# Performance work log

Hardware: AMD Instinct MI355X
Metric: run time of the kernel (lower is better)

The kernel has to match this reference:

```python
"""Hybrid interleaved decoder trunk: 2 post-norm (DeepNorm) layers alternating
forgetting attention (FoX) and a causal multi-scale pooling mixer, each branch
widened Mamba-style with a SiLU gate path, with 16 Hymba-style meta tokens
prepended before the first layer and dropped at the end.

Inputs:
  x            (BATCH, SEQ, D_MODEL) float32
  meta_tokens  (N_META, D_MODEL)
  fox_w_in     (D_MODEL, 4*ATTN_WIDTH + N_HEADS)  columns: q | k | v | gate z | forget logits
  fox_b_f      (N_HEADS,)
  fox_w_out    (ATTN_WIDTH, D_MODEL)
  ln0_g, ln0_b (D_MODEL,)
  pool_w_in    (D_MODEL, 2*POOL_WIDTH)            columns: u | gate z
  pool_w_grp   (N_POOL_GROUPS, POOL_GROUP, POOL_GROUP)
  pool_scale   (POOL_WIDTH,)
  pool_w_out   (POOL_WIDTH, D_MODEL)
  ln1_g, ln1_b (D_MODEL,)
Output: (BATCH, SEQ, D_MODEL)
"""
import jax, jax.numpy as jnp
from jax import lax

D_MODEL = 2048
BATCH = 4
SEQ = 4096
DEPTH = 2

N_META = 16
N_MIXERS = 2
N_HEADS = 16
HEAD_DIM = D_MODEL // N_HEADS
ATTN_WIDTH = N_HEADS * HEAD_DIM
FOX_IN_COLS = 4 * ATTN_WIDTH + N_HEADS
Q_BLOCK = 128
POOL_WINDOWS = (2, 4, 8, 16)
N_POOL_GROUPS = len(POOL_WINDOWS)
POOL_WIDTH = D_MODEL
POOL_GROUP = POOL_WIDTH // N_POOL_GROUPS
POOL_IN_COLS = 2 * POOL_WIDTH
ALPHA = (2.0 * DEPTH) ** 0.25
BETA = (8.0 * DEPTH) ** -0.25
LN_EPS = 1e-5


def layer_norm(x, g, b):
    xf = x.astype(jnp.float32)
    mu = jnp.mean(xf, axis=-1, keepdims=True)
    var = jnp.mean(jnp.square(xf - mu), axis=-1, keepdims=True)
    y = (xf - mu) * lax.rsqrt(var + LN_EPS)
    return (y * g.astype(jnp.float32) + b.astype(jnp.float32)).astype(x.dtype)


def _fox_attend(q_blk, c_q, q_pos, k, v, c_k, k_pos):
    s = jnp.einsum('bhqd,bhkd->bhqk', q_blk, k).astype(jnp.float32) * (HEAD_DIM ** -0.5)
    s = s + c_q[..., :, None] - c_k[..., None, :]
    mask = k_pos[None, :] <= q_pos[:, None]
    s = jnp.where(mask[None, None], s, -jnp.inf)
    p = jax.nn.softmax(s, axis=-1)
    return jnp.einsum('bhqk,bhkd->bhqd', p.astype(v.dtype), v)


def fox_mixer(h, w_in, b_f, w_out):
    B, L, _ = h.shape
    proj = h @ w_in
    q, k, v, z, f = jnp.split(proj, [ATTN_WIDTH, 2 * ATTN_WIDTH, 3 * ATTN_WIDTH, 4 * ATTN_WIDTH], axis=-1)
    to_heads = lambda t: t.reshape(B, L, N_HEADS, HEAD_DIM).transpose(0, 2, 1, 3)
    q, k, v = to_heads(q), to_heads(k), to_heads(v)
    log_f = jax.nn.log_sigmoid(f.astype(jnp.float32) + b_f.astype(jnp.float32))
    c = jnp.cumsum(log_f, axis=1).transpose(0, 2, 1)
    k_pos = jnp.arange(L)
    o_meta = _fox_attend(q[:, :, :N_META], c[:, :, :N_META], k_pos[:N_META],
                         k[:, :, :N_META], v[:, :, :N_META], c[:, :, :N_META], k_pos[:N_META])
    n_blk = (L - N_META) // Q_BLOCK
    q_r = q[:, :, N_META:].reshape(B, N_HEADS, n_blk, Q_BLOCK, HEAD_DIM).transpose(2, 0, 1, 3, 4)
    c_r = c[:, :, N_META:].reshape(B, N_HEADS, n_blk, Q_BLOCK).transpose(2, 0, 1, 3)

    def block(args):
        q_blk, c_blk, idx = args
        q_pos = N_META + idx * Q_BLOCK + jnp.arange(Q_BLOCK)
        return _fox_attend(q_blk, c_blk, q_pos, k, v, c, k_pos)

    o_r = lax.map(block, (q_r, c_r, jnp.arange(n_blk)))
    o_r = o_r.transpose(1, 2, 0, 3, 4).reshape(B, N_HEADS, n_blk * Q_BLOCK, HEAD_DIM)
    o = jnp.concatenate([o_meta, o_r], axis=2).transpose(0, 2, 1, 3).reshape(B, L, ATTN_WIDTH)
    return (o * jax.nn.silu(z)) @ w_out


def pool_mixer(h, w_in, w_grp, scale, w_out):
    B, L, _ = h.shape
    proj = h @ w_in
    u, z = jnp.split(proj, [POOL_WIDTH], axis=-1)
    uf = u.astype(jnp.float32).reshape(B, L, N_POOL_GROUPS, POOL_GROUP)
    t1 = jnp.arange(1, L + 1, dtype=jnp.float32)
    outs = []
    for g, w in enumerate(POOL_WINDOWS):
        ug = uf[:, :, g]
        cs = jnp.pad(jnp.cumsum(ug, axis=1), ((0, 0), (w, 0), (0, 0)))
        win_sum = cs[:, w:] - cs[:, :L]
        cnt = jnp.minimum(t1, float(w))[None, :, None]
        outs.append(win_sum / cnt - ug)
    d = jnp.stack(outs, axis=2)
    d = jnp.einsum('blgc,gce->blge', d, w_grp.astype(jnp.float32)).reshape(B, L, POOL_WIDTH)
    d = (d * scale.astype(jnp.float32)).astype(z.dtype)
    return (d * jax.nn.silu(z)) @ w_out


def setup_inputs(seed: int = 0) -> dict:
    key = jax.random.key(seed)
    ks = jax.random.split(key, 14)
    n = jax.random.normal
    f32 = jnp.float32
    return {
        "x": n(ks[0], (BATCH, SEQ, D_MODEL), f32),
        "meta_tokens": n(ks[1], (N_META, D_MODEL), f32),
        "fox_w_in": n(ks[2], (D_MODEL, FOX_IN_COLS), f32) * D_MODEL ** -0.5,
        "fox_b_f": 2.0 + 0.5 * n(ks[3], (N_HEADS,), f32),
        "fox_w_out": n(ks[4], (ATTN_WIDTH, D_MODEL), f32) * ATTN_WIDTH ** -0.5 * BETA,
        "ln0_g": 1.0 + 0.02 * n(ks[5], (D_MODEL,), f32),
        "ln0_b": 0.02 * n(ks[6], (D_MODEL,), f32),
        "pool_w_in": n(ks[7], (D_MODEL, POOL_IN_COLS), f32) * D_MODEL ** -0.5,
        "pool_w_grp": n(ks[8], (N_POOL_GROUPS, POOL_GROUP, POOL_GROUP), f32) * POOL_GROUP ** -0.5,
        "pool_scale": 1.0 + 0.1 * n(ks[9], (POOL_WIDTH,), f32),
        "pool_w_out": n(ks[10], (POOL_WIDTH, D_MODEL), f32) * POOL_WIDTH ** -0.5 * BETA,
        "ln1_g": 1.0 + 0.02 * n(ks[11], (D_MODEL,), f32),
        "ln1_b": 0.02 * n(ks[12], (D_MODEL,), f32),
    }


def reference(x, meta_tokens, fox_w_in, fox_b_f, fox_w_out, ln0_g, ln0_b,
              pool_w_in, pool_w_grp, pool_scale, pool_w_out, ln1_g, ln1_b):
    B = x.shape[0]
    meta = jnp.broadcast_to(meta_tokens[None].astype(x.dtype), (B, N_META, D_MODEL))
    h = jnp.concatenate([meta, x], axis=1)
    norms = ((ln0_g, ln0_b), (ln1_g, ln1_b))
    for i in range(DEPTH):
        if i % N_MIXERS == 0:
            y = fox_mixer(h, fox_w_in, fox_b_f, fox_w_out)
        else:
            y = pool_mixer(h, pool_w_in, pool_w_grp, pool_scale, pool_w_out)
        g, b = norms[i]
        h = layer_norm(ALPHA * h + y, g, b)
    return h[:, N_META:]
```

## Files before the change

### kernel.hip

```cpp
#include <hip/hip_runtime.h>
#include <hip/hip_cooperative_groups.h>
#include <cstdio>
#include <cstdint>
namespace cg = cooperative_groups;

#ifndef MK_N_LAUNCHES
#define MK_N_LAUNCHES 1
#endif

#define LAS __attribute__((address_space(3)))
typedef unsigned short bf16_t;
typedef short bf16x8 __attribute__((ext_vector_type(8)));
typedef short s16x4 __attribute__((ext_vector_type(4)));
typedef float f32x4 __attribute__((ext_vector_type(4)));
typedef float f32x2 __attribute__((ext_vector_type(2)));
typedef float f32x16 __attribute__((ext_vector_type(16)));
typedef unsigned u32x4 __attribute__((ext_vector_type(4)));
typedef unsigned u32x2 __attribute__((ext_vector_type(2)));

constexpr int DM = 2048, NB = 4, SEQ = 4096, NMETA = 16, NH = 16, HD = 128;
constexpr int M = NB * SEQ;
constexpr int LTOT = SEQ + NMETA;
constexpr int SKV = SEQ + 64;
constexpr int N1 = 8192, N1F = 8208;
constexpr float ALPHA = 1.4142135623730951f;
constexpr float LN_EPS = 1e-5f;
constexpr float ATT_SCALE = 0.08838834764831845f;

constexpr size_t MiB = 1u << 20;
constexpr size_t WS_LOGF = 1 * MiB;
constexpr size_t WS_MB = 3 * MiB;
constexpr size_t WS_PM = 3 * MiB + 256 * 1024;
constexpr size_t WS_GM = 4 * MiB;
constexpr size_t WS_T0M = 4 * MiB + 64 * 1024;
constexpr size_t WS_H1MB = 4 * MiB + 192 * 1024;
constexpr size_t WS_UM = 4 * MiB + 256 * 1024;
constexpr size_t WS_STATS = 5 * MiB;
constexpr size_t WS_W1T = 8 * MiB;
constexpr size_t WS_WOT = 41 * MiB;
constexpr size_t WS_WPT = 49 * MiB;
constexpr size_t WS_WGT = 65 * MiB;
constexpr size_t WS_WO2T = 67 * MiB;
constexpr size_t WS_H0B = 76 * MiB;
constexpr size_t WS_Q = 140 * MiB;
constexpr size_t WS_K = 204 * MiB;
constexpr size_t WS_V = 269 * MiB;
constexpr size_t WS_Z = 334 * MiB;
constexpr size_t WS_END = 398 * MiB;

constexpr int LDS_BYTES = 135168;

__device__ __forceinline__ unsigned cvt_pk_bf16(float lo, float hi) { unsigned r; asm volatile("v_cvt_pk_bf16_f32 %0, %1, %2" : "=v"(r) : "v"(lo), "v"(hi)); return r; }
__device__ __forceinline__ float bf2f(unsigned short v) { return __uint_as_float((unsigned)v << 16); }
__device__ __forceinline__ float bflo(unsigned w) { return __uint_as_float(w << 16); }
__device__ __forceinline__ float bfhi(unsigned w) { return __uint_as_float(w & 0xffff0000u); }
__device__ __forceinline__ float silu_f(float z) { return z * __builtin_amdgcn_rcpf(1.0f + __expf(-z)); }
__device__ __forceinline__ float logsig_f(float x) { return fminf(x, 0.f) - log1pf(expf(-fabsf(x))); }
__device__ __forceinline__ float wave_sum(float v) {
#pragma unroll
    for (int o = 1; o < 64; o <<= 1) v += __shfl_xor(v, o);
    return v;
}
#define LDS_WAIT() asm volatile("s_waitcnt lgkmcnt(0)" ::: "memory")

namespace pg8 {
constexpr int BM = 256, BK = 64, HALF = 128, HTB = HALF * BK * 2, STAGE_BYTES = 8 * HTB, NXCD = 8, WGM = 8;
__host__ __device__ __forceinline__ int lds_byte(int r, int c) { const int st = (r >> 4) * 2 + (c >> 5), rr = r & 15, cc = c & 31, ob = rr * 64 + cc * 2; return st * 1024 + (ob ^ (((ob >> 9) & 1) << 5)); }
__host__ __device__ __forceinline__ void stage_rc(int b, int& R, int& C) { const int st = b / 1024, sb = b % 1024, swz = sb ^ (((sb >> 9) & 1) << 5); R = (st >> 1) * 16 + swz / 64; C = (st & 1) * 32 + (swz % 64) / 2; }
__host__ __device__ __forceinline__ int perm32(int rho) { const int n = rho >> 4, i = rho & 15; return 8 * (i >> 2) + 4 * n + (i & 3); }

struct Unit { int pm, pn; };
struct Gemm { const bf16_t* A; const bf16_t* Bt; int lda, ldb, K, grp; };

struct StaticOrder {
    int nM, nN, nwg, G, c;
    __host__ __device__ void init(int M_, int N_, int G_, int c_) { nM = M_ / BM; nN = N_ / BM; nwg = nM * nN; G = G_; c = c_; }
    __host__ __device__ bool next(int i, Unit& u) const {
        const long L = (long)i * G + c; if (L >= nwg) return false;
        int wgid = (int)L; { const int q = nwg / NXCD, r = nwg % NXCD, xcd = wgid % NXCD, off = wgid / NXCD; wgid = (xcd < r ? xcd * (q + 1) : r * (q + 1) + (xcd - r) * q) + off; }
        const int nig = WGM * nN, gid = wgid / nig, fm = gid * WGM, gsz = (nM - fm) < WGM ? (nM - fm) : WGM;
        u.pm = fm + ((wgid % nig) % gsz); u.pn = (wgid % nig) / gsz; return true;
    }
};

template <class Epi, class Sched, bool ALIGN_EPI>
__device__ __forceinline__ void gemm_phase(LAS unsigned char* lds, const Gemm g, const Sched& S, const Epi& E) {
    const int tid = threadIdx.x, wid = __builtin_amdgcn_readfirstlane(tid >> 6), lane = tid & 63, wr = wid >> 2, wc = wid & 3, fr = lane & 15, fq = lane >> 4;
    const int K = g.K, nt = K / BK;
    unsigned voffA[2], voffB[2];
#pragma unroll
    for (int i = 0; i < 2; ++i) { int R, C; stage_rc(tid * 16 + i * 8192, R, C); const int Rb = Epi::PERM ? ((R & ~31) + perm32(R & 31)) : R;
        voffA[i] = (unsigned)(R * g.lda + C) * 2u; voffB[i] = (unsigned)(Rb * g.ldb + C) * 2u; }
    const size_t kstep = (size_t)(BK * 2);
    const size_t hA = (size_t)HALF * g.lda * 2, hB = (size_t)HALF * g.ldb * 2;
    const unsigned ldsw = (unsigned)wid * 1024u;
    const int aoff = lds_byte(wr * 64 + fr, fq * 8), boff = lds_byte(wc * 32 + fr, fq * 8);
#define PG8_SA(b, h) (((b) * 2 + (h)) * HTB)
#define PG8_SB(b, h) ((4 + (b) * 2 + (h)) * HTB)
#define PG8_STAGE(bufoff, gbase, voff) do { _Pragma("unroll") for (int _i = 0; _i < 2; ++_i) \
        __builtin_amdgcn_global_load_lds((const unsigned*)((const char*)(gbase) + (voff)[_i]), (LAS unsigned*)(lds + (bufoff) + ldsw + _i * 8192), 16, 0, 0); } while (0)
#define PG8_LDA(dst, b, h) do { _Pragma("unroll") for (int m = 0; m < 4; ++m) _Pragma("unroll") for (int k = 0; k < 2; ++k) dst[m][k] = *(const LAS bf16x8*)(lds + PG8_SA(b, h) + aoff + m * 2048 + k * 1024); } while (0)
#define PG8_LDB(dst, b, h) do { _Pragma("unroll") for (int n = 0; n < 2; ++n) _Pragma("unroll") for (int k = 0; k < 2; ++k) dst[n][k] = *(const LAS bf16x8*)(lds + PG8_SB(b, h) + boff + n * 2048 + k * 1024); } while (0)
#define PG8_MMA(ai, bj, At, Bt) do { __builtin_amdgcn_s_setprio(1); _Pragma("unroll") for (int m = 0; m < 4; ++m) _Pragma("unroll") for (int n = 0; n < 2; ++n) _Pragma("unroll") for (int k = 0; k < 2; ++k) \
        acc[ai][bj][m][n] = __builtin_amdgcn_mfma_f32_16x16x32_bf16(Bt[n][k], At[m][k], acc[ai][bj][m][n], 0, 0, 0); __builtin_amdgcn_s_setprio(0); } while (0)
#define PG8_WAIT_V(n) asm volatile("s_waitcnt vmcnt(" #n ")" ::: "memory")
#define PG8_WAIT_L(n) asm volatile("s_waitcnt lgkmcnt(" #n ")" ::: "memory")
#define PG8_BAR __builtin_amdgcn_s_barrier()
#define PG8_SCHED __builtin_amdgcn_sched_barrier(0)
#define PG8_UA(u) ((const char*)g.A + (size_t)(u).pm * 2 * hA + (g.grp ? (size_t)((u).pn / g.grp) * (size_t)K * 2 : (size_t)0))
#define PG8_UB(u) ((const char*)g.Bt + (size_t)(u).pn * 2 * hB)
    Unit cur, nxt; int ui = 0;
    if (!S.next(0, cur)) return;
    f32x4 acc[2][2][4][2];
#pragma unroll
    for (int a = 0; a < 2; ++a)
#pragma unroll
        for (int b = 0; b < 2; ++b)
#pragma unroll
            for (int m = 0; m < 4; ++m)
#pragma unroll
                for (int n = 0; n < 2; ++n) acc[a][b][m][n] = (f32x4){0.f, 0.f, 0.f, 0.f};
    bf16x8 At[4][2], B0[2][2], B1[2][2];
    const char* cA = PG8_UA(cur); const char* cB = PG8_UB(cur);
    PG8_STAGE(PG8_SB(0, 0), cB, voffB); PG8_STAGE(PG8_SB(0, 1), cB + hB, voffB); PG8_STAGE(PG8_SA(0, 0), cA, voffA); PG8_STAGE(PG8_SA(0, 1), cA + hA, voffA);
    if (wr == 1) PG8_BAR;
    PG8_WAIT_V(2); PG8_BAR;
    PG8_STAGE(PG8_SB(1, 0), cB + kstep, voffB); PG8_STAGE(PG8_SA(1, 0), cA + kstep, voffA); PG8_STAGE(PG8_SB(1, 1), cB + hB + kstep, voffB);
    PG8_WAIT_V(6); PG8_BAR;
    for (;;) {
        const bool has_next = S.next(ui + 1, nxt);
        const char* nA = has_next ? PG8_UA(nxt) : cA; const char* nB = has_next ? PG8_UB(nxt) : cB;
        for (int t = 0; t < nt; t += 2) {
            const bool last = (t == nt - 2);
            const char* a1 = cA + (size_t)(t + 1) * kstep;
            const char* a2 = last ? nA : cA + (size_t)(t + 2) * kstep; const char* b2 = last ? nB : cB + (size_t)(t + 2) * kstep;
            const char* a3 = a2 + kstep; const char* b3 = b2 + kstep;
            PG8_LDB(B0, 0, 0); PG8_LDB(B1, 0, 1); PG8_SCHED; PG8_LDA(At, 0, 0); PG8_STAGE(PG8_SA(1, 1), a1 + hA, voffA);
            PG8_WAIT_V(8); PG8_WAIT_L(0); PG8_BAR; PG8_MMA(0, 0, At, B0); PG8_MMA(0, 1, At, B1); PG8_BAR; PG8_SCHED;
            PG8_LDA(At, 0, 1); PG8_STAGE(PG8_SB(0, 0), b2, voffB); PG8_STAGE(PG8_SB(0, 1), b2 + hB, voffB); PG8_STAGE(PG8_SA(0, 0), a2, voffA);
            PG8_WAIT_V(8); PG8_WAIT_L(0); PG8_BAR; PG8_MMA(1, 0, At, B0); PG8_MMA(1, 1, At, B1); PG8_BAR; PG8_SCHED;
            PG8_LDB(B0, 1, 0); PG8_LDB(B1, 1, 1); PG8_SCHED; PG8_LDA(At, 1, 0); PG8_STAGE(PG8_SA(0, 1), a2 + hA, voffA);
            PG8_WAIT_V(8); PG8_WAIT_L(0); PG8_BAR; PG8_MMA(0, 0, At, B0); PG8_MMA(0, 1, At, B1); PG8_BAR; PG8_SCHED;
            PG8_LDA(At, 1, 1); PG8_STAGE(PG8_SB(1, 0), b3, voffB); PG8_STAGE(PG8_SB(1, 1), b3 + hB, voffB); PG8_STAGE(PG8_SA(1, 0), a3, voffA);
            PG8_WAIT_V(8); PG8_WAIT_L(0); PG8_BAR; PG8_MMA(1, 0, At, B0); PG8_MMA(1, 1, At, B1); PG8_BAR; PG8_SCHED;
        }
        if constexpr (ALIGN_EPI) { if (wr == 0) PG8_BAR; }
        E(acc, cur, wr, wc, fr, fq);
        if (!has_next) break;
#pragma unroll
        for (int a = 0; a < 2; ++a)
#pragma unroll
            for (int b = 0; b < 2; ++b)
#pragma unroll
                for (int m = 0; m < 4; ++m)
#pragma unroll
                    for (int n = 0; n < 2; ++n) acc[a][b][m][n] = (f32x4){0.f, 0.f, 0.f, 0.f};
        cur = nxt; cA = nA; cB = nB; ++ui;
        if constexpr (ALIGN_EPI) { if (wr == 1) PG8_BAR; }
    }
    PG8_WAIT_V(0);
    if constexpr (!ALIGN_EPI) { if (wr == 0) PG8_BAR; }
    PG8_BAR;
// ... 235 lines not shown
}
__device__ __forceinline__ void block(const BlockRef& cur, const BlockRef& nxt, char* lds, Seam& S, const bf16_t* __restrict__ Zg, bf16_t* __restrict__ G) {
    const int tid = threadIdx.x, wid = __builtin_amdgcn_readfirstlane(tid >> 6), lane = tid & 63, r32 = lane & 31, hi = lane >> 5;
    const int NT = (cur.P0 + QB - 1) / KVBLK + 1;
    const int qlo = cur.P0 + wid * QBLK, qm = qlo + r32 - 4 * hi;
    char* V_lds = lds; char* K_lds = lds + 2 * SHM_V;
    float* ws = (float*)(lds + OFF_WS) + wid * 64; float* li_l = ws; float* al_l = ws + 32;
    const float* nbk = (const float*)(lds + OFF_NBK);
    float m_reg = -1e30f, l_reg = 0; f32x16 o[4] = {};
    const int sr = tid >> 4, sc = (tid & 15) * 8, vst0 = v_st(sr, sc), vst1 = v_st(32 + sr, sc), kws = KSWZ(sr, sc * 2);
    const int vb0 = (int)(uintptr_t)V_lds + v_rd_base(lane);
    const bf16_t* Kh = cur.K;
    const unsigned rowoff = (unsigned)(sr * D + sc) * 2u, qoff = (unsigned)((wid * QBLK + r32) * D + hi * 8) * 2u;
#define RESC(a) do { if (__any((a) < 1.f)) { if (hi == 0) al_l[r32] = (a); asm volatile("s_waitcnt lgkmcnt(0)" ::: "memory");              \
                     _Pragma("unroll") for (int d_ = 0; d_ < 4; ++d_) _Pragma("unroll") for (int r = 0; r < 16; ++r) o[d_][r] *= al_l[crow(r, hi)]; } } while (0)
#define KBASE(t) ((t) * KVBLK)
#define MASKT(P0_, P1_, t) do { const int kb_ = KBASE(t); if (kb_ + KVBLK - 1 > qlo) mask_tile(P0_, P1_, qm - kb_); } while (0)
#define SEAM_K0() do { VMWN(8); SWRITE_HK(0); SBAR(); } while (0)
    f32x16 pA0, pA1, pB0, pB1; float mnA, mnB, alA, alB; bf16x8 pa0, pa1, pa2, pa3;
    SWRITE_HV(0); SBAR();
    if (NT > 1) SLOAD_H(Kh, KBASE(1));
    SBAR(); qkt<0>(pA0, pA1, K_lds, nbk, r32, hi, S.qr);
    MASKT(pA0, pA1, 0); partialSM(pA0, pA1, m_reg, mnA, alA);
    if (NT > 1) { VMW(); SWRITE_H(1); }
    __syncthreads();
#define HALF_STEP(PX0, PX1, mnX, alX, PY0, PY1, alY, t, KB, VB, SB) do {                                                      \
        SBAR(); qkt<KB>(PX0, PX1, K_lds, nbk + (t) * KVBLK, r32, hi, S.qr);                                                   \
        finishSM(PY0, PY1, alY, l_reg, pa0, pa1, pa2, pa3); SBAR();                                                           \
        if ((t) + 1 < NT) { SLOAD_H(Kh, KBASE((t) + 1)); SBAR(); }                                                        \
        pv_tile<VB>(o, vb0, pa0, pa1, pa2, pa3); MASKT(PX0, PX1, (t)); partialSM(PX0, PX1, m_reg, mnX, alX);                  \
        __syncthreads();                                                                                                      \
        if ((t) + 1 < NT) { VMW(); SWRITE_H(SB); }                                                                            \
        RESC(alX); __syncthreads(); } while (0)
    for (int t = 1; t + 1 < NT; t += 2) {
        HALF_STEP(pB0, pB1, mnB, alB, pA0, pA1, alA, t, 1, 0, 0);
        HALF_STEP(pA0, pA1, mnA, alA, pB0, pB1, alB, t + 1, 0, 1, 1);
    }
    SLOAD_H(nxt.K, 0); SBAR();
#pragma unroll
    for (int d0 = 0; d0 < 8; ++d0) S.qr[d0] = load8o(nxt.Q, qoff + d0 * 32);
    SBAR();
    finishSM(pA0, pA1, alA, l_reg, pa0, pa1, pa2, pa3); SBAR();
    pv_tile<0>(o, vb0, pa0, pa1, pa2, pa3);
    SBAR(); SEAM_K0();
    if (hi == 0) li_l[r32] = l_reg; asm volatile("s_waitcnt lgkmcnt(0)" ::: "memory");
    {
        float* stgA = (float*)(lds + (wid < 4 ? SHM_V + wid * 4096 : 2 * SHM_V + SHM_K + (wid - 4) * 4096));
        float* stgB = (float*)(lds + ATT_LDS + wid * 4096);
        const bf16_t* zp = Zg + (size_t)(cur.row0 + wid * QBLK) * DM + cur.h * HD + (size_t)(lane >> 4) * DM + (lane & 15) * 8;
        bf16_t* gp = G + (size_t)(cur.row0 + wid * QBLK) * DM + cur.h * HD + (size_t)(lane >> 4) * DM + (lane & 15) * 8;
        u32x4 zv[2][4];
#pragma unroll
        for (int p = 0; p < 2; ++p)
#pragma unroll
            for (int k = 0; k < 4; ++k) zv[p][k] = *(const u32x4*)(zp + (size_t)(16 * p + 4 * k) * DM);
        float rli[16];
#pragma unroll
        for (int r = 0; r < 16; ++r) rli[r] = __builtin_amdgcn_rcpf(li_l[crow(r, hi)]);
#pragma unroll
        for (int p = 0; p < 2; ++p) {
#pragma unroll
            for (int rr = 0; rr < 8; ++rr) { const int r = 8 * p + rr; float* dst = ((rr >> 2) ? stgB : stgA) + ((rr & 3) + 4 * hi) * 128 + r32;
#pragma unroll
                for (int d0 = 0; d0 < 4; ++d0) dst[d0 * 32] = o[d0][r] * rli[r]; }
            asm volatile("s_waitcnt lgkmcnt(0)" ::: "memory");
#pragma unroll
            for (int k = 0; k < 4; ++k) { const float* src = ((k >> 1) ? stgB : stgA) + (((k & 1) * 4 + (lane >> 4)) * 128 + (lane & 15) * 8);
                const f32x4 a0 = *(const f32x4*)src, a1 = *(const f32x4*)(src + 4); const u32x4 zw = zv[p][k];
                u32x4 w;
                w.x = cvt_pk_bf16(a0[0] * silu_f(bflo(zw.x)), a0[1] * silu_f(bfhi(zw.x))); w.y = cvt_pk_bf16(a0[2] * silu_f(bflo(zw.y)), a0[3] * silu_f(bfhi(zw.y)));
                w.z = cvt_pk_bf16(a1[0] * silu_f(bflo(zw.z)), a1[1] * silu_f(bfhi(zw.z))); w.w = cvt_pk_bf16(a1[2] * silu_f(bflo(zw.w)), a1[3] * silu_f(bfhi(zw.w)));
                *(u32x4*)(gp + (size_t)(16 * p + 4 * k) * DM) = w; }
            asm volatile("s_waitcnt lgkmcnt(0)" ::: "memory");
        }
    }
    __syncthreads();
#undef RESC
#undef KBASE
#undef MASKT
#undef SEAM_K0
#undef HALF_STEP
}
#undef ROWB
#undef VMWN
#undef SLOAD_H
#undef SWRITE_HK
#undef SWRITE_HV
#undef SWRITE_H

__device__ __forceinline__ void load_nbk(const float* __restrict__ lf, char* lds) {
    float* nbk = (float*)(lds + OFF_NBK); float* scr = (float*)(lds + OFF_SCAN);
    const int tid = threadIdx.x, lane = tid & 63, wid = tid >> 6, base = tid * 9;
    float v[9]; float s = 0.f;
#pragma unroll
    for (int j = 0; j < 9; ++j) { const int p = base + j; v[j] = p < LTOT ? lf[p] : 0.f; s += v[j]; }
    float incl = s;
#pragma unroll
    for (int off = 1; off < 64; off <<= 1) { const float t = __shfl_up(incl, off); if (lane >= off) incl += t; }
    if (lane == 63) scr[wid] = incl;
    __syncthreads();
    float wp = 0.f;
#pragma unroll
    for (int w = 0; w < 8; ++w) if (w < wid) wp += scr[w];
    float c = wp + incl - s;
    constexpr float INV = 1.0f / SCALE;
#pragma unroll
    for (int j = 0; j < 9; ++j) { c += v[j]; const int p = base + j; if (p < LTOT) { const int kk = p < NMETA ? p : p + 48; nbk[kk] = -c * INV; } }
    if (tid < 48) nbk[16 + tid] = -1e30f;
    __syncthreads();
}
struct Item { int bh, qb0, qb1; };
__device__ __forceinline__ Item decode(int L) { Item it; const int xcd = L & 7, k = L >> 3; it.bh = (k >> 3) * 8 + xcd; const int x = k & 7; it.qb0 = x; it.qb1 = 15 - x; return it; }
__device__ __forceinline__ BlockRef mkref(const Item& it, int pass, const bf16_t* Q, const bf16_t* K) {
    const int qb = pass ? it.qb1 : it.qb0; BlockRef r;
    r.Q = Q + ((size_t)it.bh * SEQ + (size_t)qb * QB) * D; r.K = K + (size_t)it.bh * SKV * D;
    r.P0 = 64 + qb * QB; r.row0 = (it.bh >> 4) * SEQ + qb * QB; r.h = it.bh & 15; return r;
}
__device__ __forceinline__ void attn_phase(char* lds, const bf16_t* Q, const bf16_t* K, const bf16_t* V, const bf16_t* Zg, bf16_t* G, const float* logf) {
    const int total = 512, stride = gridDim.x;
    int L = blockIdx.x; if (L >= total) return;
    Item it = decode(L); int pass = 0;
    BlockRef cur = mkref(it, 0, Q, K);
    load_nbk(logf + (size_t)it.bh * LTOT, lds);
    Seam S;
    prime(cur, lds, S);
    for (;;) {
        const bool more_pass = pass == 0, more_item = L + stride < total, last = !more_pass && !more_item;
        Item itn = it; int passn = pass + 1, Ln = L;
        if (!more_pass) { passn = 0; Ln = more_item ? L + stride : L; itn = decode(Ln); }
        const BlockRef nxt = last ? cur : mkref(itn, passn, Q, K);
        block(cur, nxt, lds, S, Zg, G);
        if (last) break;
        if (itn.bh != it.bh) load_nbk(logf + (size_t)itn.bh * LTOT, lds);
        cur = nxt; it = itn; pass = passn; L = Ln;
    }
}
#undef VMW
#undef SBAR
#undef KSWZ
}

__device__ __forceinline__ f32x4 wave_gemm16(const bf16_t* __restrict__ A, int lda, const bf16_t* __restrict__ Bt, int ldb, int K, int lane) {
    const int fr = lane & 15, fq = lane >> 4;
    const bf16_t* ap = A + (size_t)fr * lda + fq * 8; const bf16_t* bp = Bt + (size_t)fr * ldb + fq * 8;
    f32x4 acc = {0.f, 0.f, 0.f, 0.f};
#pragma unroll 8
    for (int k0 = 0; k0 < K; k0 += 32) {
        const bf16x8 a = *(const bf16x8*)(ap + k0), b = *(const bf16x8*)(bp + k0);
        acc = __builtin_amdgcn_mfma_f32_16x16x32_bf16(a, b, acc, 0, 0, 0);
    }
    return acc;
}

struct Args {
    const float* x; const float* meta; const float* w_in; const float* b_f; const float* w_out; const float* ln0_g; const float* ln0_b;
    const float* pw_in; const float* pw_grp; const float* p_scale; const float* pw_out; const float* ln1_g; const float* ln1_b;
    float* out; unsigned char* ws; int ph_lo, ph_hi;
};
constexpr int N_PHASES = 10;

__device__ __forceinline__ void p0_transpose_item(const float* __restrict__ W, int K, int ldw, int nblk, bf16_t* __restrict__ WT, LAS float* scr, int item, int lane) {
    const int kb = item / nblk, nb = item % nblk, k0 = 64 * kb, n0 = 32 * nb;
#pragma unroll 8
    for (int i = 0; i < 32; ++i) { const int kk = 2 * i + (lane >> 5); scr[kk * 33 + (lane & 31)] = W[(size_t)(k0 + kk) * ldw + n0 + (lane & 31)]; }
    LDS_WAIT(); asm volatile("" ::: "memory");
    const int c = lane & 7;
#pragma unroll
    for (int j = 0; j < 4; ++j) { const int n = (lane >> 3) + 8 * j; const LAS float* s = scr + (8 * c) * 33 + n;
        u32x4 o; o.x = cvt_pk_bf16(s[0 * 33], s[1 * 33]); o.y = cvt_pk_bf16(s[2 * 33], s[3 * 33]); o.z = cvt_pk_bf16(s[4 * 33], s[5 * 33]); o.w = cvt_pk_bf16(s[6 * 33], s[7 * 33]);
        *(u32x4*)(WT + (size_t)(n0 + n) * K + k0 + 8 * c) = o; }
    LDS_WAIT(); asm volatile("" ::: "memory");
}
__device__ __forceinline__ void row_to_bf16(const float* __restrict__ xrow, bf16_t* __restrict__ orow, int lane) {
    const f32x4* xr = (const f32x4*)xrow + lane; u32x2* o8 = (u32x2*)orow + lane;
    f32x4 v[8];
#pragma unroll
    for (int j = 0; j < 8; ++j) v[j] = xr[64 * j];
#pragma unroll
    for (int j = 0; j < 8; ++j) { u32x2 w; w.x = cvt_pk_bf16(v[j][0], v[j][1]); w.y = cvt_pk_bf16(v[j][2], v[j][3]); o8[64 * j] = w; }
}
__device__ __forceinline__ void ln_row(const float* __restrict__ trow, const float* __restrict__ g, const float* __restrict__ bb, bf16_t* ob, float* of, float* st, int lane) {
    const f32x4* xr = (const f32x4*)trow + lane;
    f32x4 v[8]; float s = 0.f;
#pragma unroll
    for (int j = 0; j < 8; ++j) { v[j] = xr[64 * j]; s += (v[j][0] + v[j][1]) + (v[j][2] + v[j][3]); }
    const float mean = wave_sum(s) * (1.f / DM); float s2 = 0.f;
#pragma unroll
    for (int j = 0; j < 8; ++j) { const f32x4 d = v[j] - mean; s2 += (d[0] * d[0] + d[1] * d[1]) + (d[2] * d[2] + d[3] * d[3]); }
    const float rstd = 1.0f / sqrtf(wave_sum(s2) * (1.f / DM) + LN_EPS);
    if (st && lane == 0) { st[0] = mean; st[1] = rstd; }
#pragma unroll
    for (int j = 0; j < 8; ++j) {
        const f32x4 gv = ((const f32x4*)g)[lane + 64 * j], bv = ((const f32x4*)bb)[lane + 64 * j];
        const f32x4 y = (v[j] - mean) * rstd * gv + bv;
        if (of) ((f32x4*)of)[lane + 64 * j] = y;
        if (ob) { u32x2 w; w.x = cvt_pk_bf16(y[0], y[1]); w.y = cvt_pk_bf16(y[2], y[3]); ((u32x2*)ob)[lane + 64 * j] = w; }
    }
}

__global__ void __launch_bounds__(512, 2) fwd(Args a) {
    extern __shared__ __attribute__((aligned(16))) unsigned char lds[];
    const int tid = threadIdx.x, lane = tid & 63, wid = __builtin_amdgcn_readfirstlane(tid >> 6);
    const int G = gridDim.x, bx = blockIdx.x;
    const int gw = bx * 8 + wid, NGW = G * 8;
    unsigned char* ws = a.ws;
    float* LOGF = (float*)(ws + WS_LOGF); bf16_t* MB = (bf16_t*)(ws + WS_MB); float* PM = (float*)(ws + WS_PM); bf16_t* GM = (bf16_t*)(ws + WS_GM);
    float* T0M = (float*)(ws + WS_T0M); bf16_t* H1MB = (bf16_t*)(ws + WS_H1MB); float* UM = (float*)(ws + WS_UM); float* STATS = (float*)(ws + WS_STATS);
    bf16_t* W1T = (bf16_t*)(ws + WS_W1T); bf16_t* WOT = (bf16_t*)(ws + WS_WOT); bf16_t* WPT = (bf16_t*)(ws + WS_WPT); bf16_t* WGT = (bf16_t*)(ws + WS_WGT); bf16_t* WO2T = (bf16_t*)(ws + WS_WO2T);
    bf16_t* H0B = (bf16_t*)(ws + WS_H0B); bf16_t* GB = H0B; bf16_t* EB = H0B;
    bf16_t* QB_ = (bf16_t*)(ws + WS_Q); bf16_t* H1B = QB_;
    bf16_t* KB_ = (bf16_t*)(ws + WS_K); bf16_t* UB = KB_;
    bf16_t* VB_ = (bf16_t*)(ws + WS_V); bf16_t* Z1B = VB_;
    bf16_t* ZB = (bf16_t*)(ws + WS_Z); bf16_t* DPB = ZB;
    const int lo = a.ph_lo, hi = a.ph_hi;
#ifdef ONLY_PHASE
#define IN(k) ((k) == ONLY_PHASE && lo <= (k) && (k) < hi)
#else
#define IN(k) (lo <= (k) && (k) < hi)
#endif
#define SEAM(k) do { if (IN(k) && IN((k) + 1)) cg::this_grid().sync(); } while (0)

    if (IN(0)) {
        LAS float* scr = (LAS float*)((LAS unsigned char*)lds + wid * 8448);
        constexpr int I1 = 32 * 256, IO = 32 * 64, IP = 32 * 128, IG1 = 8 * 16, IO2 = 32 * 64;
        constexpr int NITEMS = I1 + IO + IP + 4 * IG1 + IO2;
        for (int it = gw; it < NITEMS; it += NGW) {
            int r = it;
            if (r < I1) { p0_transpose_item(a.w_in, DM, N1F, 256, W1T, scr, r, lane); continue; } r -= I1;
            if (r < IO) { p0_transpose_item(a.w_out, DM, DM, 64, WOT, scr, r, lane); continue; } r -= IO;
            if (r < IP) { p0_transpose_item(a.pw_in, DM, 2 * DM, 128, WPT, scr, r, lane); continue; } r -= IP;
            if (r < 4 * IG1) { const int gq = r / IG1; p0_transpose_item(a.pw_grp + (size_t)gq * 512 * 512, 512, 512, 16, WGT + (size_t)gq * 512 * 512, scr, r % IG1, lane); continue; } r -= 4 * IG1;
            p0_transpose_item(a.pw_out, DM, DM, 64, WO2T, scr, r, lane);
        }
        for (int e = bx * 512 + tid; e < 16 * DM; e += G * 512) { const int k = e >> 4, n = e & 15; const float w = a.w_in[(size_t)k * N1F + N1 + n];
            W1T[(size_t)(N1 + n) * DM + k] = (bf16_t)(cvt_pk_bf16(w, 0.f) & 0xffffu); }
        for (int m = gw; m < M; m += NGW) row_to_bf16(a.x + (size_t)m * DM, H0B + (size_t)m * DM, lane);
        for (int m = gw; m < NMETA; m += NGW) row_to_bf16(a.meta + (size_t)m * DM, MB + (size_t)m * DM, lane);
        for (int e = bx * 512 + tid; e < NB * NH * 768 * 2; e += G * 512) { const int kv = e & 1, r = e >> 1, bh = r / 768, c = r % 768;
            u32x4 z = {0u, 0u, 0u, 0u}; *(u32x4*)((kv ? VB_ : KB_) + ((size_t)bh * SKV + 16) * HD + (size_t)c * 8) = z; }
    }
    SEAM(0);

    if (IN(1)) {
        const int fr = lane & 15, fq = lane >> 4;
        for (int t = gw; t < 513 + 1024; t += NGW) {
            if (t < 513) {
                const f32x4 acc = wave_gemm16(MB, DM, W1T + (size_t)t * 16 * DM, DM, DM, lane);
                const int n = t * 16 + fr;
#pragma unroll
                for (int i = 0; i < 4; ++i) {
                    const int r = 4 * fq + i; PM[(size_t)r * N1F + n] = acc[i];
                    if (n >= 2048 && n < 6144) { const int kv = n >= 4096, cc = n - (kv ? 4096 : 2048), h = cc >> 7, d = cc & 127; const bf16_t v = (bf16_t)(cvt_pk_bf16(acc[i], 0.f) & 0xffffu);
#pragma unroll
                        for (int b = 0; b < NB; ++b) (kv ? VB_ : KB_)[((size_t)(b * NH + h) * SKV + r) * HD + d] = v; }
                    if (n >= N1) { const float lf = logsig_f(acc[i] + a.b_f[fr]);
#pragma unroll
                        for (int b = 0; b < NB; ++b) LOGF[(size_t)(b * NH + fr) * LTOT + r] = lf; }
                }
            } else {
                const int t2 = t - 513;
                const f32x4 acc = wave_gemm16(H0B + (size_t)t2 * 16 * DM, DM, W1T + (size_t)N1 * DM, DM, DM, lane);
                const float bf = a.b_f[fr];
#pragma unroll
                for (int i = 0; i < 4; ++i) { const int row = t2 * 16 + 4 * fq + i, b = row >> 12, ii = row & 4095;
                    LOGF[(size_t)(b * NH + fr) * LTOT + NMETA + ii] = logsig_f(acc[i] + bf); }
            }
        }
        pg8::Gemm g{H0B, W1T, DM, DM, DM, 0}; pg8::StaticOrder S; S.init(M, N1, G, bx);
        pg8::EpiQKVZ E{QB_, KB_, VB_, ZB};
        pg8::gemm_phase<pg8::EpiQKVZ, pg8::StaticOrder, true>((LAS unsigned char*)lds, g, S, E);
    }
    SEAM(1);

    if (IN(2)) {
        for (int task = gw; task < 256; task += NGW) {
            const int h = task >> 4, i = task & 15; const float bf = a.b_f[h];
            const float q0 = PM[(size_t)i * N1F + h * HD + 2 * lane], q1 = PM[(size_t)i * N1F + h * HD + 2 * lane + 1];
            float ci = 0.f; for (int p = 0; p <= i; ++p) ci += logsig_f(PM[(size_t)p * N1F + N1 + h] + bf);
            float cj = 0.f, mx = -1e30f, l = 0.f, o0 = 0.f, o1 = 0.f;
            for (int j = 0; j <= i; ++j) {
                cj += logsig_f(PM[(size_t)j * N1F + N1 + h] + bf);
                const float k0 = PM[(size_t)j * N1F + 2048 + h * HD + 2 * lane], k1 = PM[(size_t)j * N1F + 2048 + h * HD + 2 * lane + 1];
                const float s = wave_sum(q0 * k0 + q1 * k1) * ATT_SCALE + ci - cj;
                const float mn = fmaxf(mx, s), al = __expf(mx - mn), p = __expf(s - mn);
                const float v0 = PM[(size_t)j * N1F + 4096 + h * HD + 2 * lane], v1 = PM[(size_t)j * N1F + 4096 + h * HD + 2 * lane + 1];
                l = l * al + p; o0 = o0 * al + p * v0; o1 = o1 * al + p * v1; mx = mn;
            }
            const float z0 = PM[(size_t)i * N1F + 6144 + h * HD + 2 * lane], z1 = PM[(size_t)i * N1F + 6144 + h * HD + 2 * lane + 1];
            const float rl = 1.0f / l;
            *(unsigned*)(GM + (size_t)i * DM + h * HD + 2 * lane) = cvt_pk_bf16(o0 * rl * silu_f(z0), o1 * rl * silu_f(z1));
        }
        att::attn_phase((char*)lds, QB_, KB_, VB_, ZB, GB, LOGF);
    }
    SEAM(2);

    if (IN(3)) {
        const int fr = lane & 15, fq = lane >> 4;
        for (int t = gw; t < 128; t += NGW) {
            const f32x4 acc = wave_gemm16(GM, DM, WOT + (size_t)t * 16 * DM, DM, DM, lane);
#pragma unroll
            for (int i = 0; i < 4; ++i) { const int r = 4 * fq + i, n = t * 16 + fr; T0M[(size_t)r * DM + n] = ALPHA * a.meta[(size_t)r * DM + n] + acc[i]; }
        }
        pg8::Gemm g{GB, WOT, DM, DM, DM, 0}; pg8::StaticOrder S; S.init(M, DM, G, bx);
        pg8::EpiT0 E{a.x, a.out};
        pg8::gemm_phase<pg8::EpiT0, pg8::StaticOrder, true>((LAS unsigned char*)lds, g, S, E);
    }
    SEAM(3);

    if (IN(4)) {
        for (int m = gw; m < M + NMETA; m += NGW) {
            if (m < M) ln_row(a.out + (size_t)m * DM, a.ln0_g, a.ln0_b, H1B + (size_t)m * DM, nullptr, STATS + 2 * (size_t)m, lane);
            else ln_row(T0M + (size_t)(m - M) * DM, a.ln0_g, a.ln0_b, H1MB + (size_t)(m - M) * DM, nullptr, nullptr, lane);
        }
    }
    SEAM(4);

    if (IN(5)) {
        const int fr = lane & 15, fq = lane >> 4;
        for (int t = gw; t < 128; t += NGW) {
            const f32x4 acc = wave_gemm16(H1MB, DM, WPT + (size_t)t * 16 * DM, DM, DM, lane);
#pragma unroll
            for (int i = 0; i < 4; ++i) UM[(size_t)(4 * fq + i) * DM + t * 16 + fr] = acc[i];
        }
        pg8::Gemm g{H1B, WPT, DM, DM, DM, 0}; pg8::StaticOrder S; S.init(M, 2 * DM, G, bx);
        pg8::EpiSplit2 E{UB, Z1B};
        pg8::gemm_phase<pg8::EpiSplit2, pg8::StaticOrder, true>((LAS unsigned char*)lds, g, S, E);
    }
    SEAM(5);

    if (IN(6)) {
        for (int it = bx * 512 + tid; it < (M / 32) * 256; it += G * 512) {
            const int chunk = it & 255, run = it >> 8, c0 = chunk * 8, gq = c0 >> 9, w = 2 << gq; const float invw = 1.0f / (float)w;
            const int row0 = run * 32, b = row0 >> 12, i0 = row0 & 4095;
            const bf16_t* Ub = UB + (size_t)(b * SEQ) * DM + c0; const float* Um = UM + c0;
            float sum[8];
#pragma unroll
            for (int e = 0; e < 8; ++e) sum[e] = 0.f;
            for (int j = 1; j < w; ++j) { const int i = i0 - j;
                if (i >= 0) { const u32x4 q = *(const u32x4*)(Ub + (size_t)i * DM);
                    sum[0] += bflo(q.x); sum[1] += bfhi(q.x); sum[2] += bflo(q.y); sum[3] += bfhi(q.y); sum[4] += bflo(q.z); sum[5] += bfhi(q.z); sum[6] += bflo(q.w); sum[7] += bfhi(q.w); }
                else { const f32x4 p0 = *(const f32x4*)(Um + (size_t)(16 + i) * DM), p1 = *(const f32x4*)(Um + (size_t)(16 + i) * DM + 4);
                    sum[0] += p0[0]; sum[1] += p0[1]; sum[2] += p0[2]; sum[3] += p0[3]; sum[4] += p1[0]; sum[5] += p1[1]; sum[6] += p1[2]; sum[7] += p1[3]; } }
#pragma unroll 4
            for (int s = 0; s < 32; ++s) { const int i = i0 + s;
                const u32x4 q = *(const u32x4*)(Ub + (size_t)i * DM);
                float f[8] = {bflo(q.x), bfhi(q.x), bflo(q.y), bfhi(q.y), bflo(q.z), bfhi(q.z), bflo(q.w), bfhi(q.w)};
                float d[8];
#pragma unroll
                for (int e = 0; e < 8; ++e) { sum[e] += f[e]; d[e] = sum[e] * invw - f[e]; }
                u32x4 o; o.x = cvt_pk_bf16(d[0], d[1]); o.y = cvt_pk_bf16(d[2], d[3]); o.z = cvt_pk_bf16(d[4], d[5]); o.w = cvt_pk_bf16(d[6], d[7]);
                *(u32x4*)(DPB + (size_t)(row0 + s) * DM + c0) = o;
                const int io = i - w + 1;
                if (io >= 0) { const u32x4 r = *(const u32x4*)(Ub + (size_t)io * DM);
                    sum[0] -= bflo(r.x); sum[1] -= bfhi(r.x); sum[2] -= bflo(r.y); sum[3] -= bfhi(r.y); sum[4] -= bflo(r.z); sum[5] -= bfhi(r.z); sum[6] -= bflo(r.w); sum[7] -= bfhi(r.w); }
                else { const f32x4 p0 = *(const f32x4*)(Um + (size_t)(16 + io) * DM), p1 = *(const f32x4*)(Um + (size_t)(16 + io) * DM + 4);
                    sum[0] -= p0[0]; sum[1] -= p0[1]; sum[2] -= p0[2]; sum[3] -= p0[3]; sum[4] -= p1[0]; sum[5] -= p1[1]; sum[6] -= p1[2]; sum[7] -= p1[3]; } }
        }
    }
    SEAM(6);

    if (IN(7)) {
        pg8::Gemm g{DPB, WGT, DM, 512, 512, 2}; pg8::StaticOrder S; S.init(M, DM, G, bx);
        pg8::EpiGate E{Z1B, a.p_scale, EB};
        pg8::gemm_phase<pg8::EpiGate, pg8::StaticOrder, true>((LAS unsigned char*)lds, g, S, E);
    }
    SEAM(7);

    if (IN(8)) {
        pg8::Gemm g{EB, WO2T, DM, DM, DM, 0}; pg8::StaticOrder S; S.init(M, DM, G, bx);
        pg8::EpiT1 E{a.out, STATS, a.ln0_g, a.ln0_b};
        pg8::gemm_phase<pg8::EpiT1, pg8::StaticOrder, true>((LAS unsigned char*)lds, g, S, E);
    }
    SEAM(8);

    if (IN(9)) {
        for (int m = gw; m < M; m += NGW) ln_row(a.out + (size_t)m * DM, a.ln1_g, a.ln1_b, nullptr, a.out + (size_t)m * DM, nullptr, lane);
    }
#undef IN
#undef SEAM
}

extern "C" void kernel_launch(void* const* d_in, const int* in_sizes, int n_in, void* d_out, int out_size, void* d_ws, size_t ws_size, hipStream_t stream) {
    static int grid = 0;
    if (grid == 0) {
        if (n_in != 13 || in_sizes[0] != M * DM || out_size != M * DM || ws_size < WS_END) { fprintf(stderr, "kernel_launch: shape/workspace mismatch (n_in %d, in0 %d, out %d, ws %zu)\n", n_in, n_in > 0 ? in_sizes[0] : -1, out_size, ws_size); grid = -1; return; }
        int dev = 0, cus = 0, per_cu = 0;
        (void)hipGetDevice(&dev); (void)hipDeviceGetAttribute(&cus, hipDeviceAttributeMultiprocessorCount, dev);
        if (hipFuncSetAttribute((const void*)fwd, hipFuncAttributeMaxDynamicSharedMemorySize, LDS_BYTES) != hipSuccess) { fprintf(stderr, "kernel_launch: hipFuncSetAttribute failed\n"); grid = -1; return; }
        if (hipOccupancyMaxActiveBlocksPerMultiprocessor(&per_cu, (const void*)fwd, 512, LDS_BYTES) != hipSuccess || per_cu < 1) { fprintf(stderr, "kernel_launch: occupancy query says %d\n", per_cu); per_cu = 1; }
        (void)hipGetLastError();
        grid = cus * 1;
        if (grid <= 0) grid = 256;
    }
    if (grid < 0) return;
    Args a{};
    a.x = (const float*)d_in[0]; a.meta = (const float*)d_in[1]; a.w_in = (const float*)d_in[2]; a.b_f = (const float*)d_in[3]; a.w_out = (const float*)d_in[4];
    a.ln0_g = (const float*)d_in[5]; a.ln0_b = (const float*)d_in[6]; a.pw_in = (const float*)d_in[7]; a.pw_grp = (const float*)d_in[8]; a.p_scale = (const float*)d_in[9];
    a.pw_out = (const float*)d_in[10]; a.ln1_g = (const float*)d_in[11]; a.ln1_b = (const float*)d_in[12];
    a.out = (float*)d_out; a.ws = (unsigned char*)d_ws;
#if MK_N_LAUNCHES == 1
    a.ph_lo = 0; a.ph_hi = N_PHASES;
    void* args[] = {&a};
    hipError_t e = hipLaunchCooperativeKernel((const void*)fwd, dim3(grid), dim3(512), args, LDS_BYTES, stream);
    if (e != hipSuccess) fprintf(stderr, "kernel_launch: cooperative launch failed: %s (grid %d)\n", hipGetErrorString(e), grid);
#else
    for (int p = 0; p < N_PHASES; ++p) { a.ph_lo = p; a.ph_hi = p + 1; hipLaunchKernelGGL(fwd, dim3(grid), dim3(512), LDS_BYTES, stream, a); }
#endif
}
```

Measured before the change: 1.941 ms.

## Replace cooperative grid sync with hierarchical per-XCD atomic barrier

Result: faster. 1.715 ms (-11.7%).

```diff
diff --git a/kernel.hip b/kernel.hip
--- a/kernel.hip
+++ b/kernel.hip
@@ -8,6 +8,9 @@
 #define MK_N_LAUNCHES 1
 #endif
 
+#ifndef PROBE_DUP
+#define PROBE_DUP -1
+#endif
 #define LAS __attribute__((address_space(3)))
 typedef unsigned short bf16_t;
 typedef short bf16x8 __attribute__((ext_vector_type(8)));
@@ -549,6 +552,67 @@
     return acc;
 }
 
+#define XB_TMO      128
+#define XB_XCNT(j)  (256  + 64 * (j))
+#define XB_XSUB(j)  (1280 + 64 * (j))
+#define XB_XGEN(j)  (2304 + 64 * (j))
+#define XB_TOP      3328
+#define XB_TOPGEN   3392
+#define XCD_BAR_WORDS 3456
+#define XB_SPIN_CAP (1u << 18)
+__device__ __forceinline__ unsigned xb_ld(unsigned* p)              { return __hip_atomic_load(p, __ATOMIC_RELAXED, __HIP_MEMORY_SCOPE_AGENT); }
+__device__ __forceinline__ unsigned xb_add(unsigned* p, unsigned v) { return __hip_atomic_fetch_add(p, v, __ATOMIC_RELAXED, __HIP_MEMORY_SCOPE_AGENT); }
+__device__ __forceinline__ unsigned xb_xcc_id() { return (unsigned)__builtin_amdgcn_s_getreg((3 << 11) | 20) & 0xFu; }
+#define XB_SPIN(cond, bar) do { unsigned _sp = 0; while (cond) { __builtin_amdgcn_s_sleep(1); \
+    if ((++_sp & 255u) == 0u) { if (xb_ld(&(bar)[XB_TMO])) break; if (_sp > XB_SPIN_CAP) { atomicAdd(&(bar)[XB_TMO], 1u); break; } } } } while (0)
+struct XcdBarrier { unsigned* bar; unsigned x; volatile LAS unsigned* st; };
+__device__ __forceinline__ XcdBarrier xcd_barrier_post(unsigned* bar, volatile LAS unsigned* st) {
+    XcdBarrier b; b.bar = bar; b.x = xb_xcc_id(); b.st = st;
+    if (threadIdx.x == 0) (void)xb_add(&bar[XB_XCNT(b.x)], 1u);
+    return b;
+}
+__device__ __forceinline__ void xcd_barrier_complete(unsigned* bar, unsigned x, unsigned& nloc, unsigned& nx) {
+    const unsigned G = gridDim.x * gridDim.y * gridDim.z;
+    unsigned sum, cnt, mine, sp = 0u;
+    for (;;) {
+        sum = 0u; cnt = 0u; mine = 0u;
+#pragma unroll
+        for (unsigned j = 0; j < 16; ++j) { const unsigned c = xb_ld(&bar[XB_XCNT(j)]); sum += c; cnt += (c > 0u) ? 1u : 0u; mine = (j == x) ? c : mine; }
+        if (sum == G) break;
+        __builtin_amdgcn_s_sleep(1);
+        if ((++sp & 255u) == 0u) { if (xb_ld(&bar[XB_TMO])) break; if (sp > XB_SPIN_CAP) { atomicAdd(&bar[XB_TMO], 1u); break; } }
+    }
+    nloc = mine > 0u ? mine : 1u; nx = cnt > 0u ? cnt : 1u;
+}
+__device__ __forceinline__ void xcd_barrier(const XcdBarrier& b) {
+    asm volatile("s_waitcnt vmcnt(0)" ::: "memory");
+    __syncthreads();
+    if (threadIdx.x == 0) {
+        unsigned* bar = b.bar;
+        __builtin_amdgcn_s_waitcnt(0);
+        unsigned nloc = b.st[0], nx = b.st[1];
+        if (nloc == 0u) { xcd_barrier_complete(bar, b.x, nloc, nx); b.st[0] = nloc; b.st[1] = nx; }
+        const unsigned old = xb_add(&bar[XB_XSUB(b.x)], 1u);
+        const unsigned gen = old / nloc;
+        if (old + 1u == (gen + 1u) * nloc) {
+            __builtin_amdgcn_fence(__ATOMIC_RELEASE, "agent");
+            asm volatile("s_waitcnt vmcnt(0)" ::: "memory");
+            const unsigned og = xb_add(&bar[XB_TOP], 1u);
+            const unsigned tg = og / nx;
+            if (og + 1u == (tg + 1u) * nx) xb_add(&bar[XB_TOPGEN], 1u);
+            else XB_SPIN(xb_ld(&bar[XB_TOPGEN]) == tg, bar);
+            __builtin_amdgcn_fence(__ATOMIC_ACQUIRE, "agent");
+            xb_add(&bar[XB_XGEN(b.x)], 1u);
+            asm volatile("s_waitcnt vmcnt(0)" ::: "memory");
+        } else {
+            XB_SPIN(xb_ld(&bar[XB_XGEN(b.x)]) == gen, bar);
+            __builtin_amdgcn_fence(__ATOMIC_ACQUIRE, "agent");
+            asm volatile("s_waitcnt vmcnt(0)" ::: "memory");
+        }
+    }
+    __syncthreads();
+}
+
 struct Args {
     const float* x; const float* meta; const float* w_in; const float* b_f; const float* w_out; const float* ln0_g; const float* ln0_b;
     const float* pw_in; const float* pw_grp; const float* p_scale; const float* pw_out; const float* ln1_g; const float* ln1_b;
@@ -610,14 +674,20 @@
     bf16_t* VB_ = (bf16_t*)(ws + WS_V); bf16_t* Z1B = VB_;
     bf16_t* ZB = (bf16_t*)(ws + WS_Z); bf16_t* DPB = ZB;
     const int lo = a.ph_lo, hi = a.ph_hi;
+    volatile LAS unsigned* bst = (volatile LAS unsigned*)((LAS unsigned char*)lds + 131072);
+    if (tid < 2) bst[tid] = 0u;
+    __syncthreads();
+    unsigned* BARW = (unsigned*)ws;
+    XcdBarrier bar; bar.bar = BARW; bar.x = 0; bar.st = bst;
 #ifdef ONLY_PHASE
 #define IN(k) ((k) == ONLY_PHASE && lo <= (k) && (k) < hi)
 #else
 #define IN(k) (lo <= (k) && (k) < hi)
 #endif
-#define SEAM(k) do { if (IN(k) && IN((k) + 1)) cg::this_grid().sync(); } while (0)
+#define SEAM(k) do { if (IN(k) && IN((k) + 1)) { if ((k) == 0) { cg::this_grid().sync(); bar = xcd_barrier_post(BARW, bst); } else xcd_barrier(bar); } } while (0)
 
     if (IN(0)) {
+        if (bx == 0) for (int e = tid; e < XCD_BAR_WORDS; e += 512) BARW[e] = 0u;
         LAS float* scr = (LAS float*)((LAS unsigned char*)lds + wid * 8448);
         constexpr int I1 = 32 * 256, IO = 32 * 64, IP = 32 * 128, IG1 = 8 * 16, IO2 = 32 * 64;
         constexpr int NITEMS = I1 + IO + IP + 4 * IG1 + IO2;
@@ -801,6 +871,6 @@
     hipError_t e = hipLaunchCooperativeKernel((const void*)fwd, dim3(grid), dim3(512), args, LDS_BYTES, stream);
     if (e != hipSuccess) fprintf(stderr, "kernel_launch: cooperative launch failed: %s (grid %d)\n", hipGetErrorString(e), grid);
 #else
-    for (int p = 0; p < N_PHASES; ++p) { a.ph_lo = p; a.ph_hi = p + 1; hipLaunchKernelGGL(fwd, dim3(grid), dim3(512), LDS_BYTES, stream, a); }
+    for (int p = 0; p < N_PHASES; ++p) for (int rep = 0; rep < (p == PROBE_DUP ? 2 : 1); ++rep) { a.ph_lo = p; a.ph_hi = p + 1; hipLaunchKernelGGL(fwd, dim3(grid), dim3(512), LDS_BYTES, stream, a); }
 #endif
 }
```
